# Optimization experiments

Hardware: AMD Instinct MI355X
Metric: run time of the kernel (lower is better)

Reference implementation:

```python
"""Hybrid decoder trunk: DEPTH layers, each a single pre-RMSNorm mixer sub-layer with
parallel head groups (Hymba-style).

One combined input projection produces [u_ssm | gate_ssm | q | k | v | gate_ret].
Head group A is an S5-style complex-diagonal state-space layer (16-channel groups,
each driving a 64-dim complex state, ZOH discretisation, associative scan, Re(C s)+D u,
then GELU + sigmoid-GLU). Head group B is RetNet retention in chunkwise-recurrent form
(rotary positions, multi-scale per-head decay, per-head RMS group norm). Each branch
is rescaled by a learned vector and multiplied by its own SiLU gate, the branch outputs
are concatenated over head groups and mapped back by one output projection, then added
to the residual stream. A final RMSNorm follows the last layer.

Inputs:  x (BATCH, SEQ, D_MODEL) float32 plus per-layer stacked parameters.
Output:  (BATCH, SEQ, D_MODEL).
"""
import math
import jax, jax.numpy as jnp
from jax import lax

D_MODEL = 4096
BATCH = 4
SEQ = 2048
DEPTH = 2

D_SSM = D_MODEL // 2
D_RET = D_MODEL // 2
D_MIX = D_SSM + D_RET
SSM_GROUP = 16
N_SSM_GROUPS = D_SSM // SSM_GROUP
SSM_STATE = 64
RET_HEADS = 8
RET_HEAD_DIM = D_RET // RET_HEADS
RET_CHUNK = 128
ROPE_BASE = 10000.0
EPS = 1e-6
DT_MIN = 0.001
DT_MAX = 0.1
D_IN_PROJ = 2 * D_SSM + 4 * D_RET


def rmsnorm(x, w):
    xf = x.astype(jnp.float32)
    y = xf * lax.rsqrt(jnp.mean(xf * xf, axis=-1, keepdims=True) + EPS)
    return (y * w.astype(jnp.float32)).astype(x.dtype)


def s5_mixer(u, lam_re, lam_im, b_re, b_im, c_re, c_im, d_skip, log_dt, w_glu, b_glu):
    """u: (B, L, D_SSM) -> (B, L, D_SSM), causal complex-diagonal SSM + GLU."""
    f32 = jnp.float32
    bsz, seq, _ = u.shape
    ug = u.astype(f32).reshape(bsz, seq, N_SSM_GROUPS, SSM_GROUP)
    lr = lam_re.astype(f32)
    li = lam_im.astype(f32)
    dt = jnp.exp(log_dt.astype(f32))[:, None]
    mag = jnp.exp(lr * dt)
    ab_re = mag * jnp.cos(li * dt)
    ab_im = mag * jnp.sin(li * dt)
    num_re = ab_re - 1.0
    num_im = ab_im
    den = lr * lr + li * li
    co_re = (num_re * lr + num_im * li) / den
    co_im = (num_im * lr - num_re * li) / den
    br = b_re.astype(f32)
    bi = b_im.astype(f32)
    bb_re = co_re[..., None] * br - co_im[..., None] * bi
    bb_im = co_re[..., None] * bi + co_im[..., None] * br
    bu_re = jnp.einsum('blgh,gnh->blgn', ug, bb_re)
    bu_im = jnp.einsum('blgh,gnh->blgn', ug, bb_im)
    a_re = jnp.broadcast_to(ab_re, (1, seq) + ab_re.shape)
    a_im = jnp.broadcast_to(ab_im, (1, seq) + ab_im.shape)

    def combine(e1, e2):
        a1r, a1i, b1r, b1i = e1
        a2r, a2i, b2r, b2i = e2
        return (a2r * a1r - a2i * a1i,
                a2r * a1i + a2i * a1r,
                a2r * b1r - a2i * b1i + b2r,
                a2r * b1i + a2i * b1r + b2i)

    _, _, s_re, s_im = lax.associative_scan(combine, (a_re, a_im, bu_re, bu_im), axis=1)
    y = (jnp.einsum('blgn,ghn->blgh', s_re, c_re.astype(f32))
         - jnp.einsum('blgn,ghn->blgh', s_im, c_im.astype(f32))
         + d_skip.astype(f32).reshape(N_SSM_GROUPS, SSM_GROUP) * ug)
    y = jax.nn.gelu(y.reshape(bsz, seq, D_SSM))
    y = y * jax.nn.sigmoid(y @ w_glu.astype(f32) + b_glu.astype(f32))
    return y


def rope(t, cos, sin):
    half = t.shape[-1] // 2
    t1, t2 = t[..., :half], t[..., half:]
    return jnp.concatenate([t1 * cos - t2 * sin, t2 * cos + t1 * sin], axis=-1)


def retention_mixer(q, k, v):
    """q,k,v: (B, L, D_RET) -> (B, L, D_RET), chunkwise-recurrent retention."""
    f32 = jnp.float32
    bsz, seq, _ = q.shape
    nc = seq // RET_CHUNK

    def heads(t):
        return t.astype(f32).reshape(bsz, seq, RET_HEADS, RET_HEAD_DIM).transpose(0, 2, 1, 3)

    q, k, v = heads(q), heads(k), heads(v)
    pos = jnp.arange(seq, dtype=f32)
    inv_freq = ROPE_BASE ** (-jnp.arange(0, RET_HEAD_DIM, 2, dtype=f32) / RET_HEAD_DIM)
    ang = pos[:, None] * inv_freq[None, :]
    cos, sin = jnp.cos(ang), jnp.sin(ang)
    q = rope(q, cos, sin)
    k = rope(k, cos, sin) * (RET_HEAD_DIM ** -0.5)
    log_gamma = jnp.log1p(-jnp.power(2.0, -5.0 - jnp.arange(RET_HEADS, dtype=f32)))

    qc = q.reshape(bsz, RET_HEADS, nc, RET_CHUNK, RET_HEAD_DIM)
    kc = k.reshape(bsz, RET_HEADS, nc, RET_CHUNK, RET_HEAD_DIM)
    vc = v.reshape(bsz, RET_HEADS, nc, RET_CHUNK, RET_HEAD_DIM)
    idx = jnp.arange(RET_CHUNK, dtype=f32)
    rel = idx[:, None] - idx[None, :]
    causal = rel >= 0
    decay_in = jnp.where(causal[None],
                         jnp.exp(jnp.where(causal, rel, 0.0)[None] * log_gamma[:, None, None]),
                         0.0)
    scores = jnp.einsum('bhnid,bhnjd->bhnij', qc, kc) * decay_in[None, :, None]
    out_intra = jnp.einsum('bhnij,bhnje->bhnie', scores, vc)
    zeta = jnp.exp((RET_CHUNK - 1.0 - idx)[None, :] * log_gamma[:, None])
    u_chunk = jnp.einsum('bhnjd,bhnje,hj->bhnde', kc, vc, zeta)
    gamma_c = jnp.exp(RET_CHUNK * log_gamma)

    def step(r, u_i):
        return r * gamma_c[None, :, None, None] + u_i, r

    r0 = jnp.zeros((bsz, RET_HEADS, RET_HEAD_DIM, RET_HEAD_DIM), f32)
    _, r_prev = lax.scan(step, r0, jnp.moveaxis(u_chunk, 2, 0))
    xi = jnp.exp((idx + 1.0)[None, :] * log_gamma[:, None])
    out_cross = jnp.einsum('bhnid,nbhde->bhnie', qc, r_prev) * xi[None, :, None, :, None]
    out = (out_intra + out_cross).reshape(bsz, RET_HEADS, seq, RET_HEAD_DIM)
    out = out * lax.rsqrt(jnp.mean(out * out, axis=-1, keepdims=True) + EPS)
    return out.transpose(0, 2, 1, 3).reshape(bsz, seq, D_RET)


def hybrid_layer(x, norm_w, w_in, lam_re, lam_im, b_re, b_im, c_re, c_im, d_skip,
                 log_dt, w_glu, b_glu, ssm_norm_w, ret_norm_w, w_out):
    f32 = jnp.float32
    h = rmsnorm(x, norm_w)
    proj = h @ w_in
    o1 = D_SSM
    o2 = o1 + D_SSM
    o3 = o2 + D_RET
    o4 = o3 + D_RET
    o5 = o4 + D_RET
    u, g_ssm, q, k, v, g_ret = (proj[..., :o1], proj[..., o1:o2], proj[..., o2:o3],
                                proj[..., o3:o4], proj[..., o4:o5], proj[..., o5:])
    y_ssm = s5_mixer(u, lam_re, lam_im, b_re, b_im, c_re, c_im, d_skip, log_dt, w_glu, b_glu)
    y_ssm = rmsnorm(y_ssm, ssm_norm_w) * jax.nn.silu(g_ssm.astype(f32))
    y_ret = retention_mixer(q, k, v) * ret_norm_w.astype(f32) * jax.nn.silu(g_ret.astype(f32))
    y = jnp.concatenate([y_ssm, y_ret], axis=-1).astype(x.dtype)
    return x + y @ w_out


def setup_inputs(seed: int = 0) -> dict:
    key = jax.random.key(seed)
    ks = jax.random.split(key, 20)
    f32 = jnp.float32
    G, N, H = N_SSM_GROUPS, SSM_STATE, SSM_GROUP
    x = jax.random.normal(ks[0], (BATCH, SEQ, D_MODEL), f32)
    norm_w = 1.0 + 0.02 * jax.random.normal(ks[1], (DEPTH, D_MODEL), f32)
    w_in = jax.random.normal(ks[2], (DEPTH, D_MODEL, D_IN_PROJ), f32) * (D_MODEL ** -0.5)
    ssm_lambda_re = -0.5 + 0.01 * jax.random.normal(ks[3], (DEPTH, G, N), f32)
    ssm_lambda_im = (jnp.pi * jnp.arange(N, dtype=f32))[None, None, :] \
        + 0.01 * jax.random.normal(ks[4], (DEPTH, G, N), f32)
    ssm_b_re = jax.random.normal(ks[5], (DEPTH, G, N, H), f32) * ((2.0 * H) ** -0.5)
    ssm_b_im = jax.random.normal(ks[6], (DEPTH, G, N, H), f32) * ((2.0 * H) ** -0.5)
    ssm_c_re = jax.random.normal(ks[7], (DEPTH, G, H, N), f32) * (0.5 ** 0.5)
    ssm_c_im = jax.random.normal(ks[8], (DEPTH, G, H, N), f32) * (0.5 ** 0.5)
    ssm_d = jax.random.normal(ks[9], (DEPTH, D_SSM), f32)
    ssm_log_dt = jax.random.uniform(ks[10], (DEPTH, G), f32,
                                    minval=math.log(DT_MIN), maxval=math.log(DT_MAX))
    ssm_w_glu = jax.random.normal(ks[11], (DEPTH, D_SSM, D_SSM), f32) * (D_SSM ** -0.5)
    ssm_b_glu = 0.01 * jax.random.normal(ks[12], (DEPTH, D_SSM), f32)
    ssm_norm_w = 1.0 + 0.02 * jax.random.normal(ks[13], (DEPTH, D_SSM), f32)
    ret_norm_w = 1.0 + 0.02 * jax.random.normal(ks[14], (DEPTH, D_RET), f32)
    w_out = jax.random.normal(ks[15], (DEPTH, D_MIX, D_MODEL), f32) * (D_MIX ** -0.5)
    final_norm_w = 1.0 + 0.02 * jax.random.normal(ks[16], (D_MODEL,), f32)
    return {"x": x, "norm_w": norm_w, "w_in": w_in,
            "ssm_lambda_re": ssm_lambda_re, "ssm_lambda_im": ssm_lambda_im,
            "ssm_b_re": ssm_b_re, "ssm_b_im": ssm_b_im,
            "ssm_c_re": ssm_c_re, "ssm_c_im": ssm_c_im,
            "ssm_d": ssm_d, "ssm_log_dt": ssm_log_dt,
            "ssm_w_glu": ssm_w_glu, "ssm_b_glu": ssm_b_glu,
            "ssm_norm_w": ssm_norm_w, "ret_norm_w": ret_norm_w,
            "w_out": w_out, "final_norm_w": final_norm_w}


def reference(x, norm_w, w_in, ssm_lambda_re, ssm_lambda_im, ssm_b_re, ssm_b_im,
              ssm_c_re, ssm_c_im, ssm_d, ssm_log_dt, ssm_w_glu, ssm_b_glu,
              ssm_norm_w, ret_norm_w, w_out, final_norm_w):
    h = x
    for layer in range(DEPTH):
        h = hybrid_layer(h, norm_w[layer], w_in[layer],
                         ssm_lambda_re[layer], ssm_lambda_im[layer],
                         ssm_b_re[layer], ssm_b_im[layer],
                         ssm_c_re[layer], ssm_c_im[layer],
                         ssm_d[layer], ssm_log_dt[layer],
                         ssm_w_glu[layer], ssm_b_glu[layer],
                         ssm_norm_w[layer], ret_norm_w[layer], w_out[layer])
    return rmsnorm(h, final_norm_w)
```

## Files before the change

kernel.hip:

```cpp
#include <hip/hip_runtime.h>
#include <cstdio>
#include <cstdint>

#ifndef FAST_SSM
#define FAST_SSM 1
#endif
#ifndef FAST_RET
#define FAST_RET 1
#endif

#ifndef ONE_LAUNCH
#define ONE_LAUNCH 1
#endif

#define LAS __attribute__((address_space(3)))
typedef unsigned short bf16_t;
typedef short bf16x8 __attribute__((ext_vector_type(8)));
typedef float f32x4 __attribute__((ext_vector_type(4)));
typedef float f32x2 __attribute__((ext_vector_type(2)));
typedef unsigned u32x4 __attribute__((ext_vector_type(4)));
typedef unsigned u32x2 __attribute__((ext_vector_type(2)));

constexpr int BATCH = 4, SEQ = 2048, DM = 4096, DEPTH = 2, DS = 2048, DR = 2048, NG = 128, SG = 16, NST = 64, RH = 8, RD = 256;
constexpr int NPROJ = 12288, MTOK = BATCH * SEQ;
// ... 450 lines not shown
    const float dtf = expf(a->in[I_LOGDT][lg]);
    __syncthreads();
    for (int e = tid; e < 17 * 64; e += 512) { const int tau = e >> 6, n = e & 63; const float lr = lrs[n], li = lis[n];
        float c, s; cis_d((double)li * (double)dtf * tau, c, s); const float mag = expf(lr * dtf * (float)tau); apr[e] = mag * c; api[e] = mag * s; }
    __syncthreads();
#pragma unroll
    for (int k = 0; k < 2; ++k) { const int e = tid + 512 * k, n = e >> 4; const float lr = lrs[n], li = lis[n];
        const float nr = apr[64 + n] - 1.f, ni = api[64 + n], den = lr * lr + li * li, cor = (nr * lr + ni * li) / den, coi = (ni * lr - nr * li) / den;
        const float br = bbr[e], bi = bbi[e];
        bbr[e] = cor * br - coi * bi; bbi[e] = cor * bi + coi * br; }
    if (tid < 64) ((float2*)(F.ws + WS_A16))[lg * 64 + tid] = make_float2(apr[16 * 64 + tid], api[16 * 64 + tid]);
    __syncthreads();
    { const int tau = tid >> 5, hp = (tid >> 1) & 15, h0 = (tid & 1) * 8; float sum[8];
#pragma unroll
      for (int j = 0; j < 8; ++j) sum[j] = 0.f;
#pragma unroll 4
      for (int n = 0; n < 64; ++n) { const float cr = crt[n * 16 + hp], ci = cit[n * 16 + hp], ar = apr[tau * 64 + n], ai = api[tau * 64 + n], pr = cr * ar - ci * ai, pi = cr * ai + ci * ar;
          const f32x4 b0 = *(const LAS f32x4*)(bbr + n * 16 + h0), b1 = *(const LAS f32x4*)(bbr + n * 16 + h0 + 4), d0 = *(const LAS f32x4*)(bbi + n * 16 + h0), d1 = *(const LAS f32x4*)(bbi + n * 16 + h0 + 4);
#pragma unroll
          for (int j = 0; j < 4; ++j) { sum[j] += pr * b0[j] - pi * d0[j]; sum[4 + j] += pr * b1[j] - pi * d1[j]; } }
#pragma unroll
      for (int j = 0; j < 8; ++j) Kt[(tau << 8) + (hp << 4) + h0 + j] = sum[j]; }
    __syncthreads();
    bf16_t* bt2 = (bf16_t*)(F.ws + WS_BT2) + (size_t)lg * 256 * A2LD;
#pragma unroll 2
    for (int e = tid; e < 256 * A2LD / 8; e += 512) { const int row = e / 48, c0 = (e % 48) * 8, t = row >> 4, hp = row & 15; float v[8];
        if (c0 < 256) { const int j = c0 >> 4, h0 = c0 & 15;
#pragma unroll
            for (int i = 0; i < 8; ++i) v[i] = (t >= j) ? Kt[((t - j) << 8) + (hp << 4) + h0 + i] : 0.f;
        } else { const int nn = c0 - 256;
#pragma unroll
            for (int i = 0; i < 8; ++i) { const int n = (nn + i) & 63; const float cr = crs[hp * 64 + n], ci = cis[hp * 64 + n], ar = apr[(t + 1) * 64 + n], ai = api[(t + 1) * 64 + n];
                v[i] = (nn < 64) ? (cr * ar - ci * ai) : -(cr * ai + ci * ar); } }
        u32x4 w; w.x = pk2(v[0], v[1]); w.y = pk2(v[2], v[3]); w.z = pk2(v[4], v[5]); w.w = pk2(v[6], v[7]);
        *(u32x4*)(bt2 + (size_t)row * A2LD + c0) = w; }
    bf16_t* pm = (bf16_t*)(F.ws + WS_PM) + (size_t)lg * 256 * 256;
#pragma unroll 2
    for (int e = tid; e < 256 * 256 / 8; e += 512) { const int row = e >> 5, c0 = (e & 31) * 8; float v[8];
        if (row < 128) { const int n = row & 63, im = row >> 6, j = c0 >> 4, h0 = c0 & 15; const float ar = apr[(15 - j) * 64 + n], ai = api[(15 - j) * 64 + n];
#pragma unroll
            for (int i = 0; i < 8; ++i) { const float br = bbr[n * 16 + h0 + i], bi = bbi[n * 16 + h0 + i]; v[i] = im ? (ar * bi + ai * br) : (ar * br - ai * bi); }
        } else {
#pragma unroll
            for (int i = 0; i < 8; ++i) v[i] = 0.f; }
        u32x4 w; w.x = pk2(v[0], v[1]); w.y = pk2(v[2], v[3]); w.z = pk2(v[4], v[5]); w.w = pk2(v[6], v[7]);
        *(u32x4*)(pm + (size_t)row * 256 + c0) = w; }
    __syncthreads();
}

__device__ __forceinline__ void p0_prologue(const Frame& F, ArgsP a, int parts = 7) {
    const int tid0 = fresh_tid(F), lane0 = tid0 & 63;
    if (parts & 1) for (int it = F.vcu; it < DEPTH * NG; it += F.G) ssm_mats_item(F, a, it / NG, it % NG);
    if (parts & 2) { float2* rope = (float2*)(F.ws + WS_ROPE);
      for (int e = F.vcu * 512 + tid0; e < SEQ * 128; e += F.G * 512) { const int pos = e >> 7, i = e & 127;
          const double inv = (double)expf(-(float)(2 * i) * (9.210340371976184f / 256.0f)); float c, s; cis_d((double)pos * inv, c, s); rope[e] = make_float2(c, s); } }
    const int gw = F.vcu * 8 + F.wave, NGW = F.G * 8;
    if (parts & 2) for (int m = gw; m < MTOK; m += NGW) {
        const f32x4* xr = (const f32x4*)(a->in[I_X] + (size_t)m * DM) + lane0; float ss = 0.f; f32x4 v[16];
#pragma unroll
        for (int j = 0; j < 16; ++j) { v[j] = xr[64 * j]; ss += (v[j][0] * v[j][0] + v[j][1] * v[j][1]) + (v[j][2] * v[j][2] + v[j][3] * v[j][3]); }
        ss = wave_sum(ss);
        u32x2* o = (u32x2*)((bf16_t*)(F.ws + WS_XB) + (size_t)m * DM) + lane0;
#pragma unroll
        for (int j = 0; j < 16; ++j) { u32x2 w; w.x = pk2(v[j][0], v[j][1]); w.y = pk2(v[j][2], v[j][3]); o[64 * j] = w; }
        ((float*)(F.ws + WS_SSQX))[(size_t)m * 64 + lane0] = (lane0 == 0) ? ss : 0.f;
    }
    constexpr int I_IN = (DM / 64) * (NPROJ / 64), I_GLU = (DS / 64) * (DS / 64), I_OUT = (DM / 64) * (DM / 64), I_L = I_IN + I_GLU + I_OUT;
    if (parts & 4) for (int it = gw; it < DEPTH * I_L; it += NGW) {
        const int l = it / I_L; int r = it % I_L;
        if (r < I_IN) { transpose_item(a->in[I_WIN] + (size_t)l * DM * NPROJ, DM, NPROJ, (bf16_t*)(F.ws + WS_WTIN) + (size_t)l * NPROJ * DM, a->in[I_NORMW] + l * DM, a->in[I_NORMW] + l * DM, 1 << 30, 1, r, lane0); continue; } r -= I_IN;
        if (r < I_GLU) { transpose_item(a->in[I_WGLU] + (size_t)l * DS * DS, DS, DS, (bf16_t*)(F.ws + WS_WTGLU) + (size_t)l * DS * DS, nullptr, nullptr, 1 << 30, 0, r, lane0); continue; } r -= I_GLU;
        transpose_item(a->in[I_WOUT] + (size_t)l * DM * DM, DM, DM, (bf16_t*)(F.ws + WS_WTOUT) + (size_t)l * DM * DM, a->in[I_SNW] + l * DS, a->in[I_RNW] + l * DR, DS, 0, r, lane0);
    }
}

__device__ __forceinline__ void stash_rstd(const Frame& F, const float* slots, int nslot, int panel, float inv_dim) {
    const int tid = fresh_tid(F);
    __syncthreads();
    if (tid < 256) { const f32x4* p = (const f32x4*)(slots + (size_t)(panel * 256 + tid) * nslot); float s = 0.f;
        for (int j = 0; j < nslot / 4; ++j) { const f32x4 t = p[j]; s += (t[0] + t[1]) + (t[2] + t[3]); }
        ((LAS float*)(F.lds + STASH_OFF))[tid] = __builtin_amdgcn_rsqf(s * inv_dim + EPS); }
    __syncthreads();
}

__device__ __forceinline__ void p1_inproj(const Frame& F, int l) {
    const bf16_t* xb = (const bf16_t*)(F.ws + WS_XB); const bf16_t* wt = (const bf16_t*)(F.ws + WS_WTIN) + (size_t)l * NPROJ * DM;
    const LAS float* rs = (const LAS float*)(F.lds + STASH_OFF);
    { pg8::StaticOrder S; S.init(MTOK, 10240, F.G, F.bid); Unit u0; S.next(0, u0);
      stash_rstd(F, (const float*)(F.ws + WS_SSQX), 64, u0.pm, 1.f / DM);
      pg8::Gemm g{xb, wt, DM, DM, DM, -1};
      EpiInProj E{rs, (bf16_t*)(F.ws + WS_A2U), (bf16_t*)(F.ws + WS_GS), (bf16_t*)(F.ws + WS_Q), (bf16_t*)(F.ws + WS_K), (bf16_t*)(F.ws + WS_GR), (const float*)(F.ws + WS_ROPE)};
      pg8::gemm_phase<EpiInProj, pg8::StaticOrder, true, true>(F.lds, g, S, E, fresh_tid(F)); }
    { pg8::StaticOrder S; S.init(DR, MTOK, F.G, F.bid); Unit u0; S.next(0, u0);
      stash_rstd(F, (const float*)(F.ws + WS_SSQX), 64, u0.pn, 1.f / DM);
      pg8::Gemm g{wt + (size_t)10240 * DM, xb, DM, DM, DM, -1};
      EpiVT E{rs, (bf16_t*)(F.ws + WS_VT)};
      pg8::gemm_phase<EpiVT, pg8::StaticOrder, true, true>(F.lds, g, S, E, fresh_tid(F)); }
}

__device__ __forceinline__ void p2_ssm(const Frame& F, ArgsP a, int l) {
    for (int it = F.vcu; it < NG * 2; it += F.G) {
        const int g = it >> 1, bp = it & 1, lg = l * NG + g;
        bf16_t* a2g = (bf16_t*)(F.ws + WS_A2U) + (size_t)g * 512 * A2LD;
        { pg8::Gemm g1{a2g, (const bf16_t*)(F.ws + WS_PM) + (size_t)lg * 256 * 256, 256, A2LD, 256, -1}; pg8::OneUnit S{bp, 0}; EpiSloc E{};
          pg8::gemm_phase<EpiSloc, pg8::OneUnit, false, true>(F.lds, g1, S, E, fresh_tid(F)); }
        LDS_WAIT(); __syncthreads();
        int t2 = fresh_tid(F); asm volatile("" : "+v"(t2));
        if (t2 < 128) {
            const int bb = t2 >> 6, n = t2 & 63; const float2 a16 = ((const float2*)(F.ws + WS_A16))[lg * 64 + n];
            const LAS float* S = (const LAS float*)F.lds + (bb * 128) * SLD; bf16_t* dst = a2g + (size_t)(bp * 256 + bb * 128) * A2LD + 256 + n;
            float sr = 0.f, si = 0.f;
#pragma unroll 8
            for (int c = 0; c < 128; ++c) { dst[(size_t)c * A2LD] = (bf16_t)f2bf(sr); dst[(size_t)c * A2LD + 64] = (bf16_t)f2bf(si);
                const float lr = S[c * SLD + n], li = S[c * SLD + 64 + n]; const float nr = a16.x * sr - a16.y * si + lr, ni = a16.x * si + a16.y * sr + li; sr = nr; si = ni; }
        }
        VM_WAIT(); __syncthreads();
        if (t2 == 0) { __builtin_amdgcn_fence(__ATOMIC_ACQUIRE, "agent"); VM_WAIT(); }
        __syncthreads();
        { pg8::Gemm g2{a2g, (const bf16_t*)(F.ws + WS_BT2) + (size_t)lg * 256 * A2LD, A2LD, A2LD, A2LD, -1}; pg8::OneUnit S{bp, 0};
          EpiSsmOut E{a2g, a->in[I_D] + (size_t)l * DS + g * 16, (bf16_t*)(F.ws + WS_YG), g};
          pg8::gemm_phase<EpiSsmOut, pg8::OneUnit, false, true>(F.lds, g2, S, E, fresh_tid(F)); }
        __syncthreads();
    }
}


typedef float f32x16 __attribute__((ext_vector_type(16)));
constexpr int RT_K0 = 0, RT_V0 = 65536, RT_P = 131072, RT_RED = 147456, RT_OLD = 528;
#define RT_BAR() do { asm volatile("s_waitcnt lgkmcnt(0)" ::: "memory"); __builtin_amdgcn_s_barrier(); asm volatile("" ::: "memory"); } while (0)
__device__ __forceinline__ void p2_ret(const Frame& F) {
    int t_ = fresh_tid(F); asm volatile("" : "+v"(t_));
    const int tid = t_, lane = tid & 63, w = F.wave, wr = w & 3, wc = w >> 2, l31 = lane & 31, hh = lane >> 5;
    LAS unsigned char* lds = F.lds;
    const bf16_t* qg = (const bf16_t*)(F.ws + WS_Q); const bf16_t* kg = (const bf16_t*)(F.ws + WS_K); const bf16_t* vtg = (const bf16_t*)(F.ws + WS_VT);
    const bf16_t* grg = (const bf16_t*)(F.ws + WS_GR); bf16_t* ycat = (bf16_t*)(F.ws + WS_YCAT);
    const unsigned koff = (unsigned)((2 * w + hh) * 4096 + ((l31 ^ ((2 * w + hh) & 15)) << 4));
    const unsigned voff = (unsigned)((8 * w + (lane >> 3)) * 16384 + (((lane & 7) ^ (((lane >> 4) + 4 * w) & 7)) << 4));
    for (int it = F.vcu; it < BATCH * RH * 8; it += F.G) {
        const int bh = it >> 3, p = it & 7, b = bh >> 3, h = bh & 7;
        const float e = __builtin_amdgcn_exp2f((float)(-5 - h));
        const float lg2 = -(e * (1.f + e * (0.5f + e * (0.33333334f + e * (0.25f + e * (0.2f + e * 0.16666667f)))))) * 1.4426950408889634f;
        for (int uu = 0; uu < 2; ++uu) {
            const int qi = uu ? p : 15 - p, ntile = 2 * (qi + 1);
            const size_t tokq = (size_t)b * SEQ + qi * 128;
            bf16x8 qf[16];
            { const bf16_t* qp = qg + (tokq + wr * 32 + l31) * DR + h * 256 + 8 * hh;
#pragma unroll
              for (int s = 0; s < 16; ++s) qf[s] = *(const bf16x8*)(qp + 16 * s); }
            f32x16 oacc[4];
#pragma unroll
            for (int db = 0; db < 4; ++db)
#pragma unroll
                for (int r = 0; r < 16; ++r) oacc[db][r] = 0.f;
#define RT_DMA(kt_, bf_) do { const char* kb_ = (const char*)(kg + ((size_t)(b * SEQ + (kt_) * 64) * DR + h * 256)) + koff; const char* vb_ = (const char*)(vtg + ((size_t)(h * 256) * MTOK + b * SEQ + (kt_) * 64)) + voff; \
            _Pragma("unroll") for (int i_ = 0; i_ < 4; ++i_) __builtin_amdgcn_global_load_lds((const unsigned*)(kb_ + i_ * 65536), (LAS unsigned*)(lds + RT_K0 + (bf_) * 32768 + (w + 8 * i_) * 1024), 16, 0, 0); \
            _Pragma("unroll") for (int i_ = 0; i_ < 4; ++i_) __builtin_amdgcn_global_load_lds((const unsigned*)(vb_ + i_ * 1048576), (LAS unsigned*)(lds + RT_V0 + (bf_) * 32768 + (w + 8 * i_) * 1024), 16, 0, 0); } while (0)
            RT_DMA(0, 0);
            asm volatile("s_waitcnt vmcnt(0)" ::: "memory"); RT_BAR();
            for (int kt = 0; kt < ntile; ++kt) {
                const int bf = kt & 1;
                if (kt + 1 < ntile) RT_DMA(kt + 1, bf ^ 1);
                int lo_ = lane; asm volatile("" : "+v"(lo_));
                const int l31 = lo_ & 31, hh = lo_ >> 5, x15 = l31 & 15, m4 = ((l31 >> 1) & 7) << 4, lane = lo_;
                f32x16 st;
#pragma unroll
                for (int r = 0; r < 16; ++r) st[r] = 0.f;
                { const LAS unsigned char* kb = lds + RT_K0 + bf * 32768 + (32 * wc + l31) * 512;
#define RT_KRD(dst, s0) do { _Pragma("unroll") for (int j_ = 0; j_ < 4; ++j_) dst[j_] = *(const LAS bf16x8*)(kb + ((((2 * ((s0) + j_)) | hh) ^ x15) << 4)); } while (0)
#define RT_KMM(src, s0) do { _Pragma("unroll") for (int j_ = 0; j_ < 4; ++j_) st = __builtin_amdgcn_mfma_f32_32x32x16_bf16(src[j_], qf[(s0) + j_], st, 0, 0, 0); } while (0)
                  bf16x8 ka[4], kc[4];
                  RT_KRD(ka, 0); __builtin_amdgcn_sched_barrier(0);
                  RT_KRD(kc, 4); RT_KMM(ka, 0); __builtin_amdgcn_sched_barrier(0);
                  RT_KRD(ka, 8); RT_KMM(kc, 4); __builtin_amdgcn_sched_barrier(0);
                  RT_KRD(kc, 12); RT_KMM(ka, 8); __builtin_amdgcn_sched_barrier(0);
                  RT_KMM(kc, 12); __builtin_amdgcn_sched_barrier(0);
#undef RT_KRD
#undef RT_KMM
                }
                { const bool diag = kt >= 2 * qi;
                  unsigned pk[8];
                  if (!diag) { const float tf = __builtin_amdgcn_exp2f((float)(128 * (qi - (kt >> 1))) * lg2);
#pragma unroll
                      for (int i = 0; i < 8; ++i) pk[i] = cvt_pk_bf16(st[2 * i] * tf, st[2 * i + 1] * tf);
                  } else { const int lim = wr * 32 + l31 + (2 * qi - kt) * 64 - 32 * wc - 4 * hh;
#pragma unroll
                      for (int i = 0; i < 8; ++i) { const int r0 = 2 * i, r1 = 2 * i + 1, o0 = (r0 & 3) + 8 * (r0 >> 2), o1 = (r1 & 3) + 8 * (r1 >> 2);
                          pk[i] = cvt_pk_bf16((o0 <= lim) ? st[r0] : 0.f, (o1 <= lim) ? st[r1] : 0.f); } }
                  LAS unsigned char* pw = lds + RT_P + ((wr * 2 + wc) * 2) * 1024 + lane * 16;
                  *(LAS u32x4*)pw = (u32x4){pk[0], pk[1], pk[2], pk[3]}; *(LAS u32x4*)(pw + 1024) = (u32x4){pk[4], pk[5], pk[6], pk[7]}; }
                RT_BAR();
                { bf16x8 pf[2][2];
#pragma unroll
                  for (int kb2 = 0; kb2 < 2; ++kb2)
#pragma unroll
                      for (int s = 0; s < 2; ++s) pf[kb2][s] = *(const LAS bf16x8*)(lds + RT_P + ((wr * 2 + kb2) * 2 + s) * 1024 + lane * 16);
                  const LAS unsigned char* vb = lds + RT_V0 + bf * 32768 + (128 * wc + l31) * 128 + 8 * hh;
#define RT_VRD(dst, db) do { _Pragma("unroll") for (int j_ = 0; j_ < 4; ++j_) { const int v_ = 4 * (j_ >> 1) + 2 * (j_ & 1); \
                      const u32x2 lo_ = *(const LAS u32x2*)(vb + (db) * 4096 + ((v_ << 4) ^ m4)), hi_ = *(const LAS u32x2*)(vb + (db) * 4096 + (((v_ + 1) << 4) ^ m4)); \
                      dst[j_] = (u32x4){lo_.x, lo_.y, hi_.x, hi_.y}; } } while (0)
#define RT_VMM(src, db) do { _Pragma("unroll") for (int j_ = 0; j_ < 4; ++j_) oacc[db] = __builtin_amdgcn_mfma_f32_32x32x16_bf16(pf[j_ >> 1][j_ & 1], __builtin_bit_cast(bf16x8, src[j_]), oacc[db], 0, 0, 0); } while (0)
                  u32x4 va[4], vc[4];
                  RT_VRD(va, 0); __builtin_amdgcn_sched_barrier(0);
                  RT_VRD(vc, 1); RT_VMM(va, 0); __builtin_amdgcn_sched_barrier(0);
                  RT_VRD(va, 2); RT_VMM(vc, 1); __builtin_amdgcn_sched_barrier(0);
                  RT_VRD(vc, 3); RT_VMM(va, 2); __builtin_amdgcn_sched_barrier(0);
                  RT_VMM(vc, 3); __builtin_amdgcn_sched_barrier(0);
#undef RT_VRD
#undef RT_VMM
                }
                asm volatile("s_waitcnt vmcnt(0)" ::: "memory"); RT_BAR();
            }
            int le_ = tid; asm volatile("" : "+v"(le_));
            const int tide = le_, l31e = le_ & 31, hhe = (le_ >> 5) & 1;
            float ssr[16];
#pragma unroll
            for (int r = 0; r < 16; ++r) { float s2 = 0.f;
#pragma unroll
                for (int db = 0; db < 4; ++db) { const float o = oacc[db][r]; s2 += o * o; }
                s2 = xor_add<1>(s2); s2 = xor_add<2>(s2); s2 = xor_add<4>(s2); s2 = xor_add<8>(s2); s2 = xor_add<16>(s2); ssr[r] = s2; }
            if (l31e == 0) {
#pragma unroll
                for (int i = 0; i < 4; ++i) *(LAS f32x4*)(lds + RT_RED + w * 128 + hhe * 64 + i * 16) = (f32x4){ssr[4 * i], ssr[4 * i + 1], ssr[4 * i + 2], ssr[4 * i + 3]}; }
            RT_BAR();
#pragma unroll
            for (int i = 0; i < 4; ++i) { const f32x4 t = *(const LAS f32x4*)(lds + RT_RED + (w ^ 4) * 128 + hhe * 64 + i * 16);
#pragma unroll
                for (int j = 0; j < 4; ++j) ssr[4 * i + j] = __builtin_amdgcn_rsqf((ssr[4 * i + j] + t[j]) * (1.f / 256.f) + EPS); }
#pragma unroll
            for (int r = 0; r < 16; ++r) { LAS unsigned char* ow = lds + (wr * 32 + 4 * hhe + (r & 3) + 8 * (r >> 2)) * RT_OLD + (128 * wc + l31e) * 2;
#pragma unroll
                for (int db = 0; db < 4; ++db) *(LAS unsigned short*)(ow + db * 64) = (unsigned short)f2bf(oacc[db][r] * ssr[r]); }
            RT_BAR();
#pragma unroll
            for (int i = 0; i < 8; ++i) { const int idx = i * 512 + tide, row = idx >> 5, ch = idx & 31; const size_t tok = tokq + row;
                const u32x4 o = *(const LAS u32x4*)(lds + row * RT_OLD + ch * 16), gv = *(const u32x4*)(grg + tok * DR + h * 256 + ch * 8);
                u32x4 y;
                y.x = cvt_pk_bf16(bf2f(o.x & 0xffffu) * bf2f(gv.x & 0xffffu), bf2f(o.x >> 16) * bf2f(gv.x >> 16)); y.y = cvt_pk_bf16(bf2f(o.y & 0xffffu) * bf2f(gv.y & 0xffffu), bf2f(o.y >> 16) * bf2f(gv.y >> 16));
                y.z = cvt_pk_bf16(bf2f(o.z & 0xffffu) * bf2f(gv.z & 0xffffu), bf2f(o.z >> 16) * bf2f(gv.z >> 16)); y.w = cvt_pk_bf16(bf2f(o.w & 0xffffu) * bf2f(gv.w & 0xffffu), bf2f(o.w >> 16) * bf2f(gv.w >> 16));
                *(u32x4*)(ycat + tok * DM + DS + h * 256 + ch * 8) = y; }
            asm volatile("s_waitcnt vmcnt(0)" ::: "memory"); RT_BAR();
#undef RT_DMA
        }
    }
}

__device__ __forceinline__ void p3_glu(const Frame& F, ArgsP a, int l) {
    pg8::StaticOrder S; S.init(MTOK, DS, F.G, F.bid);
    pg8::Gemm g{(const bf16_t*)(F.ws + WS_YG), (const bf16_t*)(F.ws + WS_WTGLU) + (size_t)l * DS * DS, DS, DS, DS, -1};
    EpiGlu E{(const bf16_t*)(F.ws + WS_YG), (const bf16_t*)(F.ws + WS_GS), a->in[I_BGLU] + (size_t)l * DS, (bf16_t*)(F.ws + WS_YCAT), (float*)(F.ws + WS_SSQ2)};
    pg8::gemm_phase<EpiGlu, pg8::StaticOrder, true, true>(F.lds, g, S, E, fresh_tid(F));
}

__device__ __forceinline__ void p4_out(const Frame& F, ArgsP a, int l) {
    pg8::StaticOrder S; S.init(MTOK, DM, F.G, F.bid); Unit u0; S.next(0, u0);
    stash_rstd(F, (const float*)(F.ws + WS_SSQ2), 32, u0.pm, 1.f / DS);
    pg8::Gemm g{(const bf16_t*)(F.ws + WS_YCAT), (const bf16_t*)(F.ws + WS_WTOUT) + (size_t)l * DM * DM, DM, DM, DM, DS / 64};
    if (l == 0) { EpiOut<false> E{(const LAS float*)(F.lds + STASH_OFF), a->in[I_X], (bf16_t*)(F.ws + WS_XB), (float*)(F.ws + WS_SSQX)};
        pg8::gemm_phase<EpiOut<false>, pg8::StaticOrder, true, true>(F.lds, g, S, E, fresh_tid(F)); }
    else { EpiOut<true> E{(const LAS float*)(F.lds + STASH_OFF), (const void*)(F.ws + WS_XB), (bf16_t*)(F.ws + WS_XB), (float*)(F.ws + WS_SSQX)};
        pg8::gemm_phase<EpiOut<true>, pg8::StaticOrder, true, true>(F.lds, g, S, E, fresh_tid(F)); }
}

__device__ __forceinline__ void p5_final(const Frame& F, ArgsP a) {
    const int lane0 = fresh_tid(F) & 63;
    const int gw = F.vcu * 8 + F.wave, NGW = F.G * 8; const f32x4* fw = (const f32x4*)a->in[I_FNW];
    for (int m = gw; m < MTOK; m += NGW) {
        const float s = wave_sum(((const float*)(F.ws + WS_SSQX))[(size_t)m * 64 + lane0]); const float rstd = __builtin_amdgcn_rsqf(s * (1.f / DM) + EPS);
        const u32x4* xr = (const u32x4*)((const bf16_t*)(F.ws + WS_XB) + (size_t)m * DM) + lane0; f32x4* orow = (f32x4*)(a->out + (size_t)m * DM);
#pragma unroll
        for (int j = 0; j < 8; ++j) { const u32x4 v = xr[64 * j]; const int c4 = (64 * j + lane0) * 2;
            const f32x4 w0 = fw[c4], w1 = fw[c4 + 1];
            orow[c4] = (f32x4){bf2f(v.x & 0xffffu), bf2f(v.x >> 16), bf2f(v.y & 0xffffu), bf2f(v.y >> 16)} * rstd * w0;
            orow[c4 + 1] = (f32x4){bf2f(v.z & 0xffffu), bf2f(v.z >> 16), bf2f(v.w & 0xffffu), bf2f(v.w >> 16)} * rstd * w1; }
    }
}


#define XB_TMO      128
#define XB_XCNT(j)  (256  + 64 * (j))
#define XB_XSUB(j)  (1280 + 64 * (j))
#define XB_XGEN(j)  (2304 + 64 * (j))
#define XB_TOP      3328
#define XB_TOPGEN   3392
#define XCD_BAR_WORDS 3456
#define XB_SPIN_CAP (1u << 18)
__device__ __forceinline__ unsigned xb_ld(unsigned* p)              { return __hip_atomic_load(p, __ATOMIC_RELAXED, __HIP_MEMORY_SCOPE_AGENT); }
__device__ __forceinline__ unsigned xb_add(unsigned* p, unsigned v) { return __hip_atomic_fetch_add(p, v, __ATOMIC_RELAXED, __HIP_MEMORY_SCOPE_AGENT); }
__device__ __forceinline__ unsigned xb_xcc_id() { return (unsigned)__builtin_amdgcn_s_getreg((3 << 11) | 20) & 0xFu; }
#define XB_SPIN(cond, bar) do { unsigned _sp = 0; while (cond) { __builtin_amdgcn_s_sleep(1); \
    if ((++_sp & 255u) == 0u) { if (xb_ld(&(bar)[XB_TMO])) break; if (_sp > XB_SPIN_CAP) { atomicAdd(&(bar)[XB_TMO], 1u); break; } } } } while (0)
struct XcdBarrier { unsigned* bar; unsigned x; volatile LAS unsigned* st; };
__device__ __forceinline__ XcdBarrier xcd_barrier_post(unsigned* bar, volatile LAS unsigned* st, bool leader) {
    XcdBarrier b; b.bar = bar; b.x = xb_xcc_id(); b.st = st;
    if (leader) (void)xb_add(&bar[XB_XCNT(b.x)], 1u);
    return b;
}
__device__ __forceinline__ void xcd_barrier_complete(unsigned* bar, unsigned x, unsigned& nloc, unsigned& nx) {
    const unsigned G = gridDim.x * gridDim.y * gridDim.z;
    unsigned sum, cnt, mine, sp = 0u;
    for (;;) {
        sum = 0u; cnt = 0u; mine = 0u;
#pragma unroll
        for (unsigned j = 0; j < 16; ++j) { const unsigned c = xb_ld(&bar[XB_XCNT(j)]); sum += c; cnt += (c > 0u) ? 1u : 0u; mine = (j == x) ? c : mine; }
        if (sum == G) break;
        __builtin_amdgcn_s_sleep(1);
        if ((++sp & 255u) == 0u) { if (xb_ld(&bar[XB_TMO])) break; if (sp > XB_SPIN_CAP) { atomicAdd(&bar[XB_TMO], 1u); break; } }
    }
    nloc = mine > 0u ? mine : 1u; nx = cnt > 0u ? cnt : 1u;
}
__device__ __forceinline__ void xcd_barrier(const XcdBarrier& b, bool leader) {
    asm volatile("s_waitcnt vmcnt(0)" ::: "memory");
    __syncthreads();
    if (leader) {
        unsigned* bar = b.bar;
        __builtin_amdgcn_s_waitcnt(0);
        unsigned nloc = b.st[0], nx = b.st[1];
        if (nloc == 0u) { xcd_barrier_complete(bar, b.x, nloc, nx); b.st[0] = nloc; b.st[1] = nx; }
        const unsigned old = xb_add(&bar[XB_XSUB(b.x)], 1u);
        const unsigned gen = old / nloc;
        if (old + 1u == (gen + 1u) * nloc) {
            __builtin_amdgcn_fence(__ATOMIC_RELEASE, "agent");
            asm volatile("s_waitcnt vmcnt(0)" ::: "memory");
            const unsigned og = xb_add(&bar[XB_TOP], 1u);
            const unsigned tg = og / nx;
            if (og + 1u == (tg + 1u) * nx) xb_add(&bar[XB_TOPGEN], 1u);
            else XB_SPIN(xb_ld(&bar[XB_TOPGEN]) == tg, bar);
            __builtin_amdgcn_fence(__ATOMIC_ACQUIRE, "agent");
            xb_add(&bar[XB_XGEN(b.x)], 1u);
            asm volatile("s_waitcnt vmcnt(0)" ::: "memory");
        } else {
            XB_SPIN(xb_ld(&bar[XB_XGEN(b.x)]) == gen, bar);
            __builtin_amdgcn_fence(__ATOMIC_ACQUIRE, "agent");
            asm volatile("s_waitcnt vmcnt(0)" ::: "memory");
        }
    }
    __syncthreads();
}

constexpr int NPH = 2 + 4 * DEPTH;
__global__ void __launch_bounds__(512, 2) mk_fwd(Args args) {
    extern __shared__ __attribute__((aligned(16))) unsigned char lds_raw[];
    Frame F; F.lds = (LAS unsigned char*)lds_raw; F.G = gridDim.x;
    volatile LAS unsigned* bst = (volatile LAS unsigned*)(F.lds + BAR_ST_OFF);
    if (threadIdx.x < 2) bst[threadIdx.x] = 0u;
    __syncthreads();
    const XcdBarrier gbar = xcd_barrier_post((unsigned*)(args.ws + WS_CTL), bst, threadIdx.x == 0);
    const int wave0 = __builtin_amdgcn_readfirstlane((int)threadIdx.x >> 6);
    for (int ph = args.ph_lo; ph < args.ph_hi; ++ph) {
        ArgsP ap = (ArgsP)__builtin_amdgcn_kernarg_segment_ptr(); asm volatile("" : "+s"(ap));
        { F.wave = wave0;
          int b_ = blockIdx.x; asm volatile("" : "+s"(b_)); F.bid = b_; F.vcu = (F.G % 8 == 0) ? (b_ % 8) * (F.G / 8) + b_ / 8 : b_;
          size_t z_ = 0; asm volatile("" : "+s"(z_)); F.ws = ap->ws + z_; }
#ifndef PHMASK
#define PHMASK 127
#endif
        if (ph == 0) { if (PHMASK & 1) p0_prologue(F, ap); }
        else if (ph == NPH - 1) { if (PHMASK & 32) p5_final(F, ap); }
        else { const int l = (ph - 1) >> 2, s = (ph - 1) & 3;
            if (s == 0) { if (PHMASK & 2) p1_inproj(F, l); }
            else if (s == 1) {
#if FAST_SSM
                if (PHMASK & 4) p2_ssm(F, ap, l);
#endif
#if FAST_RET
                if (PHMASK & 64) p2_ret(F);
#endif
            }
            else if (s == 2) { if (PHMASK & 8) p3_glu(F, ap, l); }
            else { if (PHMASK & 16) p4_out(F, ap, l); } }
#ifdef REPEAT_MASK
        __syncthreads();
        { const int s2 = (ph - 1) & 3, l2 = (ph - 1) >> 2;
          if (ph == 0) { if (REPEAT_MASK & 1) p0_prologue(F, ap); if (REPEAT_MASK >> 8) p0_prologue(F, ap, REPEAT_MASK >> 8); }
          else if (ph < NPH - 1) {
            if (s2 == 0 && (REPEAT_MASK & 2)) p1_inproj(F, l2);
            if (s2 == 1 && (REPEAT_MASK & 4)) p2_ssm(F, ap, l2);
            if (s2 == 1 && (REPEAT_MASK & 64)) p2_ret(F);
            if (s2 == 2 && (REPEAT_MASK & 8)) p3_glu(F, ap, l2);
            if (s2 == 3 && (REPEAT_MASK & 16)) p4_out(F, ap, l2); } }
#endif
        if (ph + 1 < args.ph_hi) xcd_barrier(gbar, fresh_tid(F) == 0);
    }
}

__global__ void __launch_bounds__(64) naive_ssm(Args args, int l) {
    const int b = blockIdx.x >> 7, g = blockIdx.x & 127, lg = l * NG + g, n = threadIdx.x;
    const double dt = (double)expf(args.in[I_LOGDT][lg]);
    const float lr = args.in[I_LRE][lg * 64 + n], li = args.in[I_LIM][lg * 64 + n];
    float ac, as; cis_d((double)li * dt, ac, as); const float mag = expf(lr * (float)dt); const float ar = mag * ac, ai = mag * as;
    const float nr = ar - 1.f, ni = ai, den = lr * lr + li * li, cor = (nr * lr + ni * li) / den, coi = (ni * lr - nr * li) / den;
    float bbr[16], bbi[16], cr[16], ci[16];
#pragma unroll
    for (int h = 0; h < 16; ++h) { const float br = args.in[I_BRE][(size_t)(lg * 64 + n) * 16 + h], bi = args.in[I_BIM][(size_t)(lg * 64 + n) * 16 + h];
        bbr[h] = cor * br - coi * bi; bbi[h] = cor * bi + coi * br; cr[h] = args.in[I_CRE][(size_t)(lg * 16 + h) * 64 + n]; ci[h] = args.in[I_CIM][(size_t)(lg * 16 + h) * 64 + n]; }
// ... 114 lines not shown
```

Measured before the change: 2.515 ms.

## Interleave retention K/V prefetch DMA with MFMA and use 128-bit V LDS reads

In the retention kernel's inner key-tile loop, the next tile's K and V global-to-LDS loads are now split into four pieces each and issued between the QK^T and PV MFMA groups. Previously all eight were issued together at the top of the iteration. The K row mapping is also permuted, with the causal-mask offsets recomputed to match, so that V fragments can be read with single 128-bit LDS loads instead of two 64-bit loads. The aim is to overlap memory traffic with matrix math and cut LDS read instructions. The mask and layout remapping is delicate and could give wrong results or bank conflicts if the index algebra is off.

```diff
diff --git a/kernel.hip b/kernel.hip
--- a/kernel.hip
+++ b/kernel.hip
@@ -626,28 +626,27 @@
             for (int db = 0; db < 4; ++db)
 #pragma unroll
                 for (int r = 0; r < 16; ++r) oacc[db][r] = 0.f;
-#define RT_DMA(kt_, bf_) do { const char* kb_ = (const char*)(kg + ((size_t)(b * SEQ + (kt_) * 64) * DR + h * 256)) + koff; const char* vb_ = (const char*)(vtg + ((size_t)(h * 256) * MTOK + b * SEQ + (kt_) * 64)) + voff; \
-            _Pragma("unroll") for (int i_ = 0; i_ < 4; ++i_) __builtin_amdgcn_global_load_lds((const unsigned*)(kb_ + i_ * 65536), (LAS unsigned*)(lds + RT_K0 + (bf_) * 32768 + (w + 8 * i_) * 1024), 16, 0, 0); \
-            _Pragma("unroll") for (int i_ = 0; i_ < 4; ++i_) __builtin_amdgcn_global_load_lds((const unsigned*)(vb_ + i_ * 1048576), (LAS unsigned*)(lds + RT_V0 + (bf_) * 32768 + (w + 8 * i_) * 1024), 16, 0, 0); } while (0)
-            RT_DMA(0, 0);
+#define RT_DMA_K(kt_, bf_, i_) __builtin_amdgcn_global_load_lds((const unsigned*)((const char*)(kg + ((size_t)(b * SEQ + (kt_) * 64) * DR + h * 256)) + koff + (i_) * 65536), (LAS unsigned*)(lds + RT_K0 + (bf_) * 32768 + (w + 8 * (i_)) * 1024), 16, 0, 0)
+#define RT_DMA_V(kt_, bf_, i_) __builtin_amdgcn_global_load_lds((const unsigned*)((const char*)(vtg + ((size_t)(h * 256) * MTOK + b * SEQ + (kt_) * 64)) + voff + (i_) * 1048576), (LAS unsigned*)(lds + RT_V0 + (bf_) * 32768 + (w + 8 * (i_)) * 1024), 16, 0, 0)
+            RT_DMA_K(0, 0, 0); RT_DMA_K(0, 0, 1); RT_DMA_K(0, 0, 2); RT_DMA_K(0, 0, 3); RT_DMA_V(0, 0, 0); RT_DMA_V(0, 0, 1); RT_DMA_V(0, 0, 2); RT_DMA_V(0, 0, 3);
             asm volatile("s_waitcnt vmcnt(0)" ::: "memory"); RT_BAR();
             for (int kt = 0; kt < ntile; ++kt) {
-                const int bf = kt & 1;
-                if (kt + 1 < ntile) RT_DMA(kt + 1, bf ^ 1);
+                const int bf = kt & 1; const bool pre = kt + 1 < ntile;
                 int lo_ = lane; asm volatile("" : "+v"(lo_));
-                const int l31 = lo_ & 31, hh = lo_ >> 5, x15 = l31 & 15, m4 = ((l31 >> 1) & 7) << 4, lane = lo_;
+                const int l31 = lo_ & 31, hh = lo_ >> 5, m4 = ((l31 >> 1) & 7) << 4, lane = lo_;
+                const int kap = (l31 & 0x13) | ((l31 & 4) << 1) | ((l31 & 8) >> 1), x15 = kap & 15;
                 f32x16 st;
 #pragma unroll
                 for (int r = 0; r < 16; ++r) st[r] = 0.f;
-                { const LAS unsigned char* kb = lds + RT_K0 + bf * 32768 + (32 * wc + l31) * 512;
+                { const LAS unsigned char* kb = lds + RT_K0 + bf * 32768 + (32 * wc + kap) * 512;
 #define RT_KRD(dst, s0) do { _Pragma("unroll") for (int j_ = 0; j_ < 4; ++j_) dst[j_] = *(const LAS bf16x8*)(kb + ((((2 * ((s0) + j_)) | hh) ^ x15) << 4)); } while (0)
 #define RT_KMM(src, s0) do { _Pragma("unroll") for (int j_ = 0; j_ < 4; ++j_) st = __builtin_amdgcn_mfma_f32_32x32x16_bf16(src[j_], qf[(s0) + j_], st, 0, 0, 0); } while (0)
                   bf16x8 ka[4], kc[4];
                   RT_KRD(ka, 0); __builtin_amdgcn_sched_barrier(0);
-                  RT_KRD(kc, 4); RT_KMM(ka, 0); __builtin_amdgcn_sched_barrier(0);
-                  RT_KRD(ka, 8); RT_KMM(kc, 4); __builtin_amdgcn_sched_barrier(0);
-                  RT_KRD(kc, 12); RT_KMM(ka, 8); __builtin_amdgcn_sched_barrier(0);
-                  RT_KMM(kc, 12); __builtin_amdgcn_sched_barrier(0);
+                  RT_KRD(kc, 4); RT_KMM(ka, 0); if (pre) RT_DMA_K(kt + 1, bf ^ 1, 0); __builtin_amdgcn_sched_barrier(0);
+                  RT_KRD(ka, 8); RT_KMM(kc, 4); if (pre) RT_DMA_K(kt + 1, bf ^ 1, 1); __builtin_amdgcn_sched_barrier(0);
+                  RT_KRD(kc, 12); RT_KMM(ka, 8); if (pre) RT_DMA_K(kt + 1, bf ^ 1, 2); __builtin_amdgcn_sched_barrier(0);
+                  RT_KMM(kc, 12); if (pre) RT_DMA_K(kt + 1, bf ^ 1, 3); __builtin_amdgcn_sched_barrier(0);
 #undef RT_KRD
 #undef RT_KMM
                 }
@@ -656,9 +655,9 @@
                   if (!diag) { const float tf = __builtin_amdgcn_exp2f((float)(128 * (qi - (kt >> 1))) * lg2);
 #pragma unroll
                       for (int i = 0; i < 8; ++i) pk[i] = cvt_pk_bf16(st[2 * i] * tf, st[2 * i + 1] * tf);
-                  } else { const int lim = wr * 32 + l31 + (2 * qi - kt) * 64 - 32 * wc - 4 * hh;
-#pragma unroll
-                      for (int i = 0; i < 8; ++i) { const int r0 = 2 * i, r1 = 2 * i + 1, o0 = (r0 & 3) + 8 * (r0 >> 2), o1 = (r1 & 3) + 8 * (r1 >> 2);
+                  } else { const int lim = wr * 32 + l31 + (2 * qi - kt) * 64 - 32 * wc - 8 * hh;
+#pragma unroll
+                      for (int i = 0; i < 8; ++i) { const int r0 = 2 * i, r1 = 2 * i + 1, o0 = 16 * (r0 >> 3) + (r0 & 7), o1 = 16 * (r1 >> 3) + (r1 & 7);
                           pk[i] = cvt_pk_bf16((o0 <= lim) ? st[r0] : 0.f, (o1 <= lim) ? st[r1] : 0.f); } }
                   LAS unsigned char* pw = lds + RT_P + ((wr * 2 + wc) * 2) * 1024 + lane * 16;
                   *(LAS u32x4*)pw = (u32x4){pk[0], pk[1], pk[2], pk[3]}; *(LAS u32x4*)(pw + 1024) = (u32x4){pk[4], pk[5], pk[6], pk[7]}; }
@@ -668,17 +667,15 @@
                   for (int kb2 = 0; kb2 < 2; ++kb2)
 #pragma unroll
                       for (int s = 0; s < 2; ++s) pf[kb2][s] = *(const LAS bf16x8*)(lds + RT_P + ((wr * 2 + kb2) * 2 + s) * 1024 + lane * 16);
-                  const LAS unsigned char* vb = lds + RT_V0 + bf * 32768 + (128 * wc + l31) * 128 + 8 * hh;
-#define RT_VRD(dst, db) do { _Pragma("unroll") for (int j_ = 0; j_ < 4; ++j_) { const int v_ = 4 * (j_ >> 1) + 2 * (j_ & 1); \
-                      const u32x2 lo_ = *(const LAS u32x2*)(vb + (db) * 4096 + ((v_ << 4) ^ m4)), hi_ = *(const LAS u32x2*)(vb + (db) * 4096 + (((v_ + 1) << 4) ^ m4)); \
-                      dst[j_] = (u32x4){lo_.x, lo_.y, hi_.x, hi_.y}; } } while (0)
-#define RT_VMM(src, db) do { _Pragma("unroll") for (int j_ = 0; j_ < 4; ++j_) oacc[db] = __builtin_amdgcn_mfma_f32_32x32x16_bf16(pf[j_ >> 1][j_ & 1], __builtin_bit_cast(bf16x8, src[j_]), oacc[db], 0, 0, 0); } while (0)
-                  u32x4 va[4], vc[4];
+                  const LAS unsigned char* vb = lds + RT_V0 + bf * 32768 + (128 * wc + l31) * 128;
+#define RT_VRD(dst, db) do { _Pragma("unroll") for (int j_ = 0; j_ < 4; ++j_) dst[j_] = *(const LAS bf16x8*)(vb + (db) * 4096 + (((4 * (j_ >> 1) + 2 * (j_ & 1) + hh) << 4) ^ m4)); } while (0)
+#define RT_VMM(src, db) do { _Pragma("unroll") for (int j_ = 0; j_ < 4; ++j_) oacc[db] = __builtin_amdgcn_mfma_f32_32x32x16_bf16(pf[j_ >> 1][j_ & 1], src[j_], oacc[db], 0, 0, 0); } while (0)
+                  bf16x8 va[4], vc[4];
                   RT_VRD(va, 0); __builtin_amdgcn_sched_barrier(0);
-                  RT_VRD(vc, 1); RT_VMM(va, 0); __builtin_amdgcn_sched_barrier(0);
-                  RT_VRD(va, 2); RT_VMM(vc, 1); __builtin_amdgcn_sched_barrier(0);
-                  RT_VRD(vc, 3); RT_VMM(va, 2); __builtin_amdgcn_sched_barrier(0);
-                  RT_VMM(vc, 3); __builtin_amdgcn_sched_barrier(0);
+                  RT_VRD(vc, 1); RT_VMM(va, 0); if (pre) RT_DMA_V(kt + 1, bf ^ 1, 0); __builtin_amdgcn_sched_barrier(0);
+                  RT_VRD(va, 2); RT_VMM(vc, 1); if (pre) RT_DMA_V(kt + 1, bf ^ 1, 1); __builtin_amdgcn_sched_barrier(0);
+                  RT_VRD(vc, 3); RT_VMM(va, 2); if (pre) RT_DMA_V(kt + 1, bf ^ 1, 2); __builtin_amdgcn_sched_barrier(0);
+                  RT_VMM(vc, 3); if (pre) RT_DMA_V(kt + 1, bf ^ 1, 3); __builtin_amdgcn_sched_barrier(0);
 #undef RT_VRD
 #undef RT_VMM
                 }
@@ -713,7 +710,8 @@
                 y.z = cvt_pk_bf16(bf2f(o.z & 0xffffu) * bf2f(gv.z & 0xffffu), bf2f(o.z >> 16) * bf2f(gv.z >> 16)); y.w = cvt_pk_bf16(bf2f(o.w & 0xffffu) * bf2f(gv.w & 0xffffu), bf2f(o.w >> 16) * bf2f(gv.w >> 16));
                 *(u32x4*)(ycat + tok * DM + DS + h * 256 + ch * 8) = y; }
             asm volatile("s_waitcnt vmcnt(0)" ::: "memory"); RT_BAR();
-#undef RT_DMA
+#undef RT_DMA_K
+#undef RT_DMA_V
         }
     }
 }
```

New measurement: 2.488 ms. About the same (-1.1%).
